# Optimization experiments

Measured on AMD Instinct MI355X. Metric: run time of the kernel, lower is better.

Reference implementation:

```python
"""Hybrid diffusion / flow-matching backbone: DEPTH interleaved layers over latent tokens with an un-noised context prefix.

Layer l uses token mixer (l mod 3): 0 = 2-D neighbourhood attention, 1 = bidirectional RG-LRU recurrent block, 2 = short gated convolution.
Every layer: macaron half-step SwiGLU -> token mixer -> macaron half-step SwiGLU. Each sub-layer is adaLN-modulated
(shift/scale/gate from SiLU(cond)) and followed by a DeepNorm post-LayerNorm: x <- LN(alpha*x + gate*f(mod(x))).
Latent tokens are modulated by c, context tokens by c_ctx; both streams use the same layer weights.

Inputs:  x (BATCH, SEQ, D_MODEL), c (BATCH, D_MODEL), ctx (BATCH, CTX_LEN, D_MODEL), c_ctx (D_MODEL,), plus weights.
Output:  latent stream (BATCH, SEQ, D_MODEL).
"""
import jax, jax.numpy as jnp
from jax import lax

D_MODEL = 1024
BATCH = 8
SEQ = 2048
DEPTH = 4

GRID_W = 64
CTX_LEN = 256
N_MIXERS = 3
N_NA = len(range(0, DEPTH, N_MIXERS))
N_LRU = len(range(1, DEPTH, N_MIXERS))
N_SC = len(range(2, DEPTH, N_MIXERS))
NA_HEADS = 16
NA_HEAD_DIM = D_MODEL // NA_HEADS
WIN_ROWS = 8
WIN_COLS = 16
D_RNN = 128 * ((4 * D_MODEL // 3 + 64) // 128)
LRU_BLOCKS = 16
LRU_BLOCK_W = D_RNN // LRU_BLOCKS
LRU_CONV_W = 4
LRU_C = 8.0
SC_CONV_W = 3
D_FF = 256 * ((8 * D_MODEL // 3 + 128) // 256)
N_MOD = 9
ALPHA = (2 * DEPTH) ** 0.25
BETA = (8 * DEPTH) ** -0.25
LN_EPS = 1e-5
NEG_INF = -1e30


def layer_norm(x, g, b):
    xf = x.astype(jnp.float32)
    mu = xf.mean(-1, keepdims=True)
    var = jnp.square(xf - mu).mean(-1, keepdims=True)
    return ((xf - mu) * lax.rsqrt(var + LN_EPS)).astype(x.dtype) * g + b


def modulation(cond, w, b):
    m = jax.nn.silu(cond) @ w + b
    return m.reshape(cond.shape[0], N_MOD, 1, D_MODEL)


def modulate(t, m, j):
    return t * (1 + m[:, 3 * j + 1]) + m[:, 3 * j]


def post_norm(t, m, j, y, g, b):
    return layer_norm(ALPHA * t + m[:, 3 * j + 2] * y, g, b)


def swiglu(h, w_in, w_out):
    g, u = jnp.split(h @ w_in, 2, axis=-1)
    return (jax.nn.silu(g) * u) @ w_out


def ffn_half(t, m, j, w_in, w_out, g, b):
    return post_norm(t, m, j, 0.5 * swiglu(modulate(t, m, j), w_in, w_out), g, b)


def dwconv_centred(u, w):
    k = w.shape[0]
    left = k // 2
    right = k - 1 - left
    return lax.conv_general_dilated(
        u, w[:, None, :].astype(u.dtype), window_strides=(1,), padding=[(left, right)],
        dimension_numbers=('NWC', 'WIO', 'NWC'), feature_group_count=u.shape[-1])


def na_mixer(h, hc, w_qkv, w_o, rpb, need_ctx):
    """Latent queries: one softmax over their clamped kr x 16 grid window (with 2-D relative bias) plus all context keys.
    Context queries: softmax over all context keys."""
    B, S, _ = h.shape
    L = hc.shape[1]
    rows = S // GRID_W
    kr = min(WIN_ROWS, rows)
    scale = NA_HEAD_DIM ** -0.5
    grid = (B, rows, GRID_W, NA_HEADS, NA_HEAD_DIM)
    q, k, v = [t.reshape(grid) for t in jnp.split(h @ w_qkv, 3, axis=-1)]
    kc, vc = [t.reshape(B, L, NA_HEADS, NA_HEAD_DIM) for t in jnp.split(hc @ w_qkv[:, D_MODEL:], 2, axis=-1)]

    col = jnp.arange(GRID_W)
    col_start = jnp.clip(col - WIN_COLS // 2, 0, GRID_W - WIN_COLS)
    kcol = col[None, :]
    col_in = (kcol >= col_start[:, None]) & (kcol < col_start[:, None] + WIN_COLS)
    dcol_idx = jnp.clip(kcol - col[:, None], 1 - WIN_COLS, WIN_COLS - 1) + WIN_COLS - 1

    def row_block(r):
        r0 = jnp.clip(r - kr // 2, 0, rows - kr)
        kb = lax.dynamic_slice_in_dim(k, r0, kr, axis=1)
        vb = lax.dynamic_slice_in_dim(v, r0, kr, axis=1)
        qr = lax.dynamic_index_in_dim(q, r, axis=1, keepdims=False)
        drow_idx = r0 + jnp.arange(kr) - r + WIN_ROWS - 1
        bias = rpb[:, drow_idx[None, :, None], dcol_idx[:, None, :]].astype(jnp.float32)
        s_loc = jnp.einsum('bqhd,bjkhd->bhqjk', qr, kb).astype(jnp.float32) * scale + bias
        s_loc = jnp.where(col_in[:, None, :], s_loc, NEG_INF)
        s_ctx = jnp.einsum('bqhd,blhd->bhql', qr, kc).astype(jnp.float32) * scale
        s = jnp.concatenate([s_loc.reshape(B, NA_HEADS, GRID_W, kr * GRID_W), s_ctx], axis=-1)
        p = jax.nn.softmax(s, axis=-1).astype(vb.dtype)
        p_loc = p[..., :kr * GRID_W].reshape(B, NA_HEADS, GRID_W, kr, GRID_W)
        p_ctx = p[..., kr * GRID_W:]
        return (jnp.einsum('bhqjk,bjkhd->bqhd', p_loc, vb)
                + jnp.einsum('bhql,blhd->bqhd', p_ctx, vc))

    o = lax.map(row_block, jnp.arange(rows))
    y = jnp.moveaxis(o, 0, 1).reshape(B, S, D_MODEL) @ w_o
    yc = None
    if need_ctx:
        qc = (hc @ w_qkv[:, :D_MODEL]).reshape(B, L, NA_HEADS, NA_HEAD_DIM)
        sc = jnp.einsum('bqhd,bkhd->bhqk', qc, kc).astype(jnp.float32) * scale
        pc = jax.nn.softmax(sc, axis=-1).astype(vc.dtype)
        yc = jnp.einsum('bhqk,bkhd->bqhd', pc, vc).reshape(B, L, D_MODEL) @ w_o
    return y, yc


def rglru_coeffs(u, w_g, b_g, lam):
    B, T, _ = u.shape
    ub = u.reshape(B, T, LRU_BLOCKS, LRU_BLOCK_W)
    gates = jnp.einsum('btnk,gnkj->gbtnj', ub, w_g).reshape(2, B, T, D_RNN) + b_g[:, None, None]
    gates = gates.astype(jnp.float32)
    r = jax.nn.sigmoid(gates[0])
    i = jax.nn.sigmoid(gates[1])
    log_a = -LRU_C * r * jax.nn.softplus(-lam.astype(jnp.float32))
    a = jnp.exp(log_a)
    b = jnp.sqrt(-jnp.expm1(2 * log_a)) * (i * u.astype(jnp.float32))
    return a, b


def linear_scan(a, b, reverse):
    def combine(e1, e2):
        a1, b1 = e1
        a2, b2 = e2
        return a1 * a2, a2 * b1 + b2
    return lax.associative_scan(combine, (a, b), axis=1, reverse=reverse)


def lru_mixer(h, hc, w_in, conv_w, conv_b, w_g, b_g, lam, w_out, need_ctx):
    """Griffin recurrent block, bidirectional: GeLU branch * (sum over directions of RG-LRU(conv4(W x))).
    Context runs its own scans; each latent scan starts from that direction's final context state."""
    gate_l, u_l = jnp.split(h @ w_in, 2, axis=-1)
    u_l = dwconv_centred(u_l, conv_w) + conv_b
    if need_ctx:
        gate_c, u_c = jnp.split(hc @ w_in, 2, axis=-1)
    else:
        u_c = hc @ w_in[:, D_RNN:]
    u_c = dwconv_centred(u_c, conv_w) + conv_b
    ys_l = []
    ys_c = []
    for d, rev in enumerate((False, True)):
        a_c, b_c = rglru_coeffs(u_c, w_g[d], b_g[d], lam[d])
        _, h_c = linear_scan(a_c, b_c, rev)
        h0 = h_c[:, 0] if rev else h_c[:, -1]
        a_l, b_l = rglru_coeffs(u_l, w_g[d], b_g[d], lam[d])
        a_cum, h_l = linear_scan(a_l, b_l, rev)
        ys_l.append(h_l + a_cum * h0[:, None])
        if need_ctx:
            ys_c.append(h_c)
    y = (jax.nn.gelu(gate_l) * (ys_l[0] + ys_l[1]).astype(h.dtype)) @ w_out
    yc = None
    if need_ctx:
        yc = (jax.nn.gelu(gate_c) * (ys_c[0] + ys_c[1]).astype(hc.dtype)) @ w_out
    return y, yc


def sc_mixer(h, hc, w_in, conv_w, w_out, need_ctx):
    """y = W_out(B * conv3(C * (W_in x))) on each sequence separately."""
    def one(t):
        bg, cg, u = jnp.split(t @ w_in, 3, axis=-1)
        return (bg * dwconv_centred(cg * u, conv_w)) @ w_out
    return one(h), (one(hc) if need_ctx else None)


def setup_inputs(seed: int = 0) -> dict:
    key = jax.random.key(seed)
    ks = jax.random.split(key, 24)
    f32 = jnp.float32

    def nrm(k, shape, scale):
        return jax.random.normal(k, shape, f32) * scale

    a_pow = jax.random.uniform(ks[18], (N_LRU, 2, D_RNN), f32, 0.9, 0.999)
    a_base = a_pow ** (1.0 / LRU_C)
    return {
        "x": nrm(ks[0], (BATCH, SEQ, D_MODEL), 1.0),
        "c": nrm(ks[1], (BATCH, D_MODEL), 1.0),
        "ctx": nrm(ks[2], (BATCH, CTX_LEN, D_MODEL), 1.0),
        "c_ctx": nrm(ks[3], (D_MODEL,), 1.0),
        "mod_w": nrm(ks[4], (DEPTH, D_MODEL, N_MOD * D_MODEL), 0.5 * D_MODEL ** -0.5),
        "mod_b": nrm(ks[5], (DEPTH, N_MOD * D_MODEL), 0.02),
        "ln_g": 1.0 + nrm(ks[6], (DEPTH, 3, D_MODEL), 0.02),
        "ln_b": nrm(ks[7], (DEPTH, 3, D_MODEL), 0.02),
        "ffn_w_in": nrm(ks[8], (DEPTH, 2, D_MODEL, 2 * D_FF), D_MODEL ** -0.5),
        "ffn_w_out": nrm(ks[9], (DEPTH, 2, D_FF, D_MODEL), BETA * D_FF ** -0.5),
        "na_w_qkv": nrm(ks[10], (N_NA, D_MODEL, 3 * D_MODEL), D_MODEL ** -0.5),
        "na_w_o": nrm(ks[11], (N_NA, D_MODEL, D_MODEL), BETA * D_MODEL ** -0.5),
        "na_rpb": nrm(ks[12], (N_NA, NA_HEADS, 2 * WIN_ROWS - 1, 2 * WIN_COLS - 1), 0.1),
        "lru_w_in": nrm(ks[13], (N_LRU, D_MODEL, 2 * D_RNN), D_MODEL ** -0.5),
        "lru_conv_w": nrm(ks[14], (N_LRU, LRU_CONV_W, D_RNN), LRU_CONV_W ** -0.5),
        "lru_conv_b": nrm(ks[15], (N_LRU, D_RNN), 0.02),
        "lru_w_gates": nrm(ks[16], (N_LRU, 2, 2, LRU_BLOCKS, LRU_BLOCK_W, LRU_BLOCK_W), LRU_BLOCK_W ** -0.5),
        "lru_b_gates": nrm(ks[17], (N_LRU, 2, 2, D_RNN), 0.02),
        "lru_lambda": jnp.log(a_base) - jnp.log1p(-a_base),
        "lru_w_out": nrm(ks[19], (N_LRU, D_RNN, D_MODEL), BETA * D_RNN ** -0.5),
        "sc_w_in": nrm(ks[20], (N_SC, D_MODEL, 3 * D_MODEL), D_MODEL ** -0.5),
        "sc_conv_w": nrm(ks[21], (N_SC, SC_CONV_W, D_MODEL), SC_CONV_W ** -0.5),
        "sc_w_out": nrm(ks[22], (N_SC, D_MODEL, D_MODEL), BETA * D_MODEL ** -0.5),
    }


def reference(x, c, ctx, c_ctx, mod_w, mod_b, ln_g, ln_b, ffn_w_in, ffn_w_out, na_w_qkv, na_w_o, na_rpb,
              lru_w_in, lru_conv_w, lru_conv_b, lru_w_gates, lru_b_gates, lru_lambda, lru_w_out,
              sc_w_in, sc_conv_w, sc_w_out):
    xc = ctx
    for l in range(DEPTH):
        kind = l % N_MIXERS
        idx = l // N_MIXERS
        ctx_out = l < DEPTH - 1
        ctx_in = ctx_out or kind != 2
        m = modulation(c, mod_w[l], mod_b[l])
        mc = modulation(c_ctx[None], mod_w[l], mod_b[l]) if ctx_in else None

        x = ffn_half(x, m, 0, ffn_w_in[l, 0], ffn_w_out[l, 0], ln_g[l, 0], ln_b[l, 0])
        if ctx_in:
            xc = ffn_half(xc, mc, 0, ffn_w_in[l, 0], ffn_w_out[l, 0], ln_g[l, 0], ln_b[l, 0])

        h = modulate(x, m, 1)
        hc = modulate(xc, mc, 1) if ctx_in else None
        if kind == 0:
            y, yc = na_mixer(h, hc, na_w_qkv[idx], na_w_o[idx], na_rpb[idx], ctx_out)
        elif kind == 1:
            y, yc = lru_mixer(h, hc, lru_w_in[idx], lru_conv_w[idx], lru_conv_b[idx], lru_w_gates[idx],
                              lru_b_gates[idx], lru_lambda[idx], lru_w_out[idx], ctx_out)
        else:
            y, yc = sc_mixer(h, hc, sc_w_in[idx], sc_conv_w[idx], sc_w_out[idx], ctx_out)
        x = post_norm(x, m, 1, y, ln_g[l, 1], ln_b[l, 1])

        x = ffn_half(x, m, 2, ffn_w_in[l, 1], ffn_w_out[l, 1], ln_g[l, 2], ln_b[l, 2])
        if ctx_out:
            xc = post_norm(xc, mc, 1, yc, ln_g[l, 1], ln_b[l, 1])
            xc = ffn_half(xc, mc, 2, ffn_w_in[l, 1], ffn_w_out[l, 1], ln_g[l, 2], ln_b[l, 2])
    return x
```

## Files before the change

kernel.hip:

```cpp
#include <hip/hip_runtime.h>
#include <hip/hip_cooperative_groups.h>
#include <cstdio>
#include <cstdint>
namespace cg = cooperative_groups;
namespace pg8 {
#define PG8_LAS __attribute__((address_space(3)))
typedef unsigned short bf16_t;
typedef short bf16x8 __attribute__((ext_vector_type(8)));
typedef float f32x4 __attribute__((ext_vector_type(4)));
typedef unsigned u32x4 __attribute__((ext_vector_type(4)));
constexpr int BM = 256, BK = 64, HALF = 128, HTB = HALF * BK * 2  , STAGE_BYTES = 8 * HTB, NXCD = 8, WGM = 8;

__host__ __device__ __forceinline__ int lds_byte(int r, int c) { const int st = (r >> 4) * 2 + (c >> 5), rr = r & 15, cc = c & 31, ob = rr * 64 + cc * 2; return st * 1024 + (ob ^ (((ob >> 9) & 1) << 5)); }
__host__ __device__ __forceinline__ void stage_rc(int b, int& R, int& C) { const int st = b / 1024, sb = b % 1024, swz = sb ^ (((sb >> 9) & 1) << 5); R = (st >> 1) * 16 + swz / 64; C = (st & 1) * 32 + (swz % 64) / 2; }
__host__ __device__ __forceinline__ int perm32(int rho) { const int n = rho >> 4, i = rho & 15; return 8 * (i >> 2) + 4 * n + (i & 3); }

struct Unit { int pm, pn; };
struct Gemm { const bf16_t* A; const bf16_t* Bt; int M, N, K; };

struct StaticOrder {
    int nM, nN, nwg, G, c;
    __host__ __device__ void init(int M, int N, int G_, int c_) { nM = M / BM; nN = N / BM; nwg = nM * nN; G = G_; c = c_; }
    __host__ __device__ bool next(int i, Unit& u) const {
        const long L = (long)i * G + c; if (L >= nwg) return false;
// ... 136 lines not shown
    S.a_ready(cur);
    if constexpr (SP2) {
        PG8_STAGE(PG8_SB(0, 0), cB, voffB); PG8_STAGE(PG8_SB(0, 1), cB + hstep, voffB); PG8_STAGE(PG8_SA(0, 0), cA, voffA); PG8_STAGE(PG8_SA(0, 1), cA + hstep, voffA);
        if (wr == 1) PG8_BAR;
        PG8_WAIT_V(2); PG8_BAR;
        PG8_STAGE(PG8_SB(1, 0), cB + kstep, voffB); PG8_STAGE(PG8_SA(1, 0), cA + kstep, voffA); PG8_STAGE(PG8_SB(1, 1), cB + hstep + kstep, voffB);
        PG8_WAIT_V(6); PG8_BAR;
    } else {
        PG8_STAGE(PG8_SB(0, 0), cB, voffB); PG8_STAGE(PG8_SA(0, 0), cA, voffA); PG8_STAGE(PG8_SB(0, 1), cB + hstep, voffB); PG8_STAGE(PG8_SA(0, 1), cA + hstep, voffA);
        if (wr == 1) PG8_BAR;
        PG8_WAIT_V(4); PG8_BAR;
        PG8_STAGE(PG8_SB(1, 0), cB + kstep, voffB); PG8_STAGE(PG8_SA(1, 0), cA + kstep, voffA); PG8_STAGE(PG8_SB(1, 1), cB + hstep + kstep, voffB);
        PG8_WAIT_V(6); PG8_BAR;
    }
    for (;;) {
        const bool has_next = S.next(ui + 1, nxt);
        const char* nA = has_next ? (const char*)g.A + (size_t)nxt.pm * tstep : cA; const char* nB = has_next ? (const char*)g.Bt + (size_t)nxt.pn * tstep : cB;
        for (int t = 0; t < nt; t += 2) {
            const bool last = (t == nt - 2);
            const char* a1 = cA + (size_t)(t + 1) * kstep;
            const char* a2 = last ? nA : cA + (size_t)(t + 2) * kstep; const char* b2 = last ? nB : cB + (size_t)(t + 2) * kstep;
            const char* a3 = a2 + kstep; const char* b3 = b2 + kstep;
            if (last && has_next) S.a_ready(nxt);
            if constexpr (SP2) {
            PG8_LDB(B0, 0, 0); PG8_LDB(B1, 0, 1); PG8_SCHED; PG8_LDA(At, 0, 0); PG8_STAGE(PG8_SA(1, 1), a1 + hstep, voffA);
            PG8_WAIT_V(8); PG8_WAIT_L(0); PG8_BAR; PG8_MMA(0, 0, At, B0); PG8_MMA(0, 1, At, B1); PG8_BAR; PG8_SCHED;
            PG8_LDA(At, 0, 1); PG8_STAGE(PG8_SB(0, 0), b2, voffB); PG8_STAGE(PG8_SB(0, 1), b2 + hstep, voffB); PG8_STAGE(PG8_SA(0, 0), a2, voffA);
            PG8_WAIT_V(8); PG8_WAIT_L(0); PG8_BAR; PG8_MMA(1, 0, At, B0); PG8_MMA(1, 1, At, B1); PG8_BAR; PG8_SCHED;
            PG8_LDB(B0, 1, 0); PG8_LDB(B1, 1, 1); PG8_SCHED; PG8_LDA(At, 1, 0); PG8_STAGE(PG8_SA(0, 1), a2 + hstep, voffA);
            PG8_WAIT_V(8); PG8_WAIT_L(0); PG8_BAR; PG8_MMA(0, 0, At, B0); PG8_MMA(0, 1, At, B1); PG8_BAR; PG8_SCHED;
            PG8_LDA(At, 1, 1); PG8_STAGE(PG8_SB(1, 0), b3, voffB); PG8_STAGE(PG8_SB(1, 1), b3 + hstep, voffB); PG8_STAGE(PG8_SA(1, 0), a3, voffA);
            PG8_WAIT_V(8); PG8_WAIT_L(0); PG8_BAR; PG8_MMA(1, 0, At, B0); PG8_MMA(1, 1, At, B1); PG8_BAR; PG8_SCHED;
            } else {
            PG8_LDB(B0, 0, 0); PG8_SCHED; PG8_LDA(At, 0, 0); PG8_STAGE(PG8_SA(1, 1), a1 + hstep, voffA);
            PG8_WAIT_L(8); PG8_BAR; PG8_WAIT_L(0); PG8_MMA(0, 0, At, B0); PG8_BAR; PG8_SCHED;
            PG8_LDB(B1, 0, 1); PG8_STAGE(PG8_SB(0, 0), b2, voffB);
            PG8_BAR; PG8_WAIT_L(0); PG8_MMA(0, 1, At, B1); PG8_BAR;
            PG8_LDA(At, 0, 1); PG8_STAGE(PG8_SA(0, 0), a2, voffA);
            PG8_BAR; PG8_WAIT_L(0); PG8_MMA(1, 0, At, B0); PG8_BAR; PG8_SCHED;
            PG8_STAGE(PG8_SB(0, 1), b2 + hstep, voffB);
            PG8_WAIT_V(6); PG8_BAR; PG8_MMA(1, 1, At, B1); PG8_BAR;
            PG8_LDB(B0, 1, 0); PG8_SCHED; PG8_LDA(At, 1, 0); PG8_STAGE(PG8_SA(0, 1), a2 + hstep, voffA);
            PG8_WAIT_L(8); PG8_BAR; PG8_WAIT_L(0); PG8_MMA(0, 0, At, B0); PG8_BAR; PG8_SCHED;
            PG8_LDB(B1, 1, 1); PG8_STAGE(PG8_SB(1, 0), b3, voffB);
            PG8_BAR; PG8_WAIT_L(0); PG8_MMA(0, 1, At, B1); PG8_BAR;
            PG8_LDA(At, 1, 1); PG8_STAGE(PG8_SA(1, 0), a3, voffA);
            PG8_BAR; PG8_WAIT_L(0); PG8_MMA(1, 0, At, B0); PG8_BAR; PG8_SCHED;
            PG8_STAGE(PG8_SB(1, 1), b3 + hstep, voffB);
            PG8_WAIT_V(6); PG8_BAR; PG8_MMA(1, 1, At, B1); PG8_BAR;
            }
        }
        if constexpr (ALIGN_EPI) { if (wr == 0) PG8_BAR; }
        if constexpr (!Epi::AFTER_DRAIN) { E(acc, cur, wr, wc, fr, fq); S.done(cur); }
        if (!has_next) break;
#pragma unroll
        for (int a = 0; a < 2; ++a)
#pragma unroll
            for (int b = 0; b < 2; ++b)
#pragma unroll
                for (int m = 0; m < 4; ++m)
#pragma unroll
                    for (int n = 0; n < 2; ++n) acc[a][b][m][n] = (f32x4){0.f, 0.f, 0.f, 0.f};
        cur = nxt; cA = nA; cB = nB; ++ui;
        if constexpr (ALIGN_EPI) { if (wr == 1) PG8_BAR; }
    }
    PG8_WAIT_V(0);
    if constexpr (!ALIGN_EPI) { if (wr == 0) PG8_BAR; }
    PG8_BAR;
    if constexpr (Epi::AFTER_DRAIN) { E.fused(acc, cur, wr, wc, fr, fq, lds, wid, lane); S.done(cur); }
#undef PG8_SA
#undef PG8_SB
#undef PG8_STAGE
#undef PG8_LDA
#undef PG8_LDB
#undef PG8_MMA
#undef PG8_WAIT_V
#undef PG8_WAIT_L
#undef PG8_BAR
#undef PG8_SCHED
}
}

#define LAS __attribute__((address_space(3)))
using pg8::bf16_t; using pg8::bf16x8; using pg8::f32x4; using pg8::u32x4; using pg8::u32x2; using pg8::cvt_pk_bf16;

constexpr int NBATCH = 8, SEQ = 2048, CTXL = 256;
constexpr int ML = NBATCH * SEQ, MC = NBATCH * CTXL, MT = ML + MC;
constexpr int DFF = 2816, DRNN = 1408, MODLD = 9216;
constexpr int LDS_BYTES = 131072;
constexpr float LOG2E = 1.4426950408889634f;

struct Params {
    const float *x, *c, *ctx, *c_ctx, *mod_w, *mod_b, *ln_g, *ln_b, *ffn_w_in, *ffn_w_out, *na_w_qkv, *na_w_o, *na_rpb,
                *lru_w_in, *lru_conv_w, *lru_conv_b, *lru_wg, *lru_bg, *lru_lam, *lru_w_out, *sc_w_in, *sc_conv_w, *sc_w_out;
    float* out;
    unsigned char* ws;
};

constexpr size_t SZ_FFN_IN = (size_t)5632 * 1024 * 2, SZ_FFN_OUT = (size_t)1024 * 2816 * 2;
constexpr size_t OFF_W_FFN_IN = 0;
constexpr size_t OFF_W_FFN_OUT = OFF_W_FFN_IN + 8 * SZ_FFN_IN;
constexpr size_t OFF_W_QK = OFF_W_FFN_OUT + 8 * SZ_FFN_OUT;
constexpr size_t OFF_W_V = OFF_W_QK + 2 * (size_t)2048 * 1024 * 2;
constexpr size_t OFF_W_O = OFF_W_V + 2 * (size_t)1024 * 1024 * 2;
constexpr size_t OFF_W_LIN = OFF_W_O + 2 * (size_t)1024 * 1024 * 2;
constexpr size_t OFF_W_LOUT = OFF_W_LIN + (size_t)2816 * 1024 * 2;
constexpr size_t OFF_W_SIN = OFF_W_LOUT + (size_t)1024 * 1408 * 2;
constexpr size_t OFF_W_SOUT = OFF_W_SIN + (size_t)3072 * 1024 * 2;
constexpr size_t OFF_W_G = OFF_W_SOUT + (size_t)1024 * 1024 * 2;
constexpr size_t OFF_MOD = OFF_W_G + (size_t)16 * 384 * 96 * 2;
constexpr size_t OFF_XZ = OFF_MOD + (size_t)4 * 9 * 9216 * 4;
constexpr size_t OFF_H = OFF_XZ + (size_t)MT * 1024 * 4;
constexpr size_t OFF_ACT = OFF_H + (size_t)MT * 1024 * 2;
constexpr size_t OFF_UCONV = OFF_ACT + (size_t)MT * 3072 * 2;
constexpr size_t OFF_LAB = OFF_UCONV + (size_t)MT * 1408 * 2 + 256;
constexpr size_t WS_END = OFF_LAB + 4 * (size_t)MT * 1408 * 2 + 256;

__device__ __forceinline__ float bf2f(unsigned v) { return __uint_as_float(v << 16); }
__device__ __forceinline__ float bflo(unsigned v) { return __uint_as_float(v << 16); }
__device__ __forceinline__ float bfhi(unsigned v) { return __uint_as_float(v & 0xffff0000u); }
__device__ __forceinline__ bf16_t f2bf(float v) { return (bf16_t)(cvt_pk_bf16(v, 0.f) & 0xffffu); }
__device__ __forceinline__ float wave_sum(float v) {
#pragma unroll
    for (int o = 1; o < 64; o <<= 1) v += __shfl_xor(v, o);
    return v;
}
__device__ __forceinline__ f32x4 mfma16(bf16x8 a, bf16x8 b, f32x4 c) { return __builtin_amdgcn_mfma_f32_16x16x32_bf16(a, b, c, 0, 0, 0); }

__device__ __forceinline__ void conv_tile(const float* src, int ld, int col0, int K, int N, int base, int Hh, bf16_t* dst, int tile, LAS float* fl, int tid) {
    const int ntn = N >> 7, kb = tile / ntn, nb = tile - kb * ntn, k0 = kb * 64, n0 = nb * 128;
    int sc;
    if (n0 < base) sc = n0; else { const int q = n0 - base, pn = q >> 8, bj = (q >> 7) & 1; sc = base + bj * Hh + 128 * pn; }
    sc += col0;
    const int nn2 = (tid & 63) * 2;
#pragma unroll
    for (int i = 0; i < 8; ++i) { const int kk = (tid >> 6) + 8 * i; const float2 v = *(const float2*)(src + (size_t)(k0 + kk) * ld + sc + nn2); fl[kk * 129 + nn2] = v.x; fl[kk * 129 + nn2 + 1] = v.y; }
    __syncthreads();
    const int kk2 = 2 * (tid & 31);
#pragma unroll
    for (int i = 0; i < 8; ++i) { const int nn = (tid >> 5) + 16 * i; const unsigned w = cvt_pk_bf16(fl[kk2 * 129 + nn], fl[(kk2 + 1) * 129 + nn]); *(unsigned*)(dst + (size_t)(n0 + nn) * K + k0 + kk2) = w; }
    __syncthreads();
}

__device__ __forceinline__ void ln_phase(float* XZ, bf16_t* H, float* out, const float* g, const float* b, const float* modn, bool is_final, int Mrows, int gw, int ngw, int lane) {
    for (int row = gw; row < Mrows; row += ngw) {
        const f32x4* zr = (const f32x4*)(XZ + (size_t)row * 1024) + lane;
        f32x4 v[4]; float s = 0.f;
#pragma unroll
        for (int j = 0; j < 4; ++j) { v[j] = zr[64 * j]; s += (v[j][0] + v[j][1]) + (v[j][2] + v[j][3]); }
        const float mean = wave_sum(s) * (1.0f / 1024.0f); float s2 = 0.f;
#pragma unroll
        for (int j = 0; j < 4; ++j) { v[j] = v[j] - mean; s2 += (v[j][0] * v[j][0] + v[j][1] * v[j][1]) + (v[j][2] * v[j][2] + v[j][3] * v[j][3]); }
        const float rstd = 1.0f / sqrtf(wave_sum(s2) * (1.0f / 1024.0f) + 1e-5f);
        const int mi = row < ML ? (row >> 11) : 8;
#pragma unroll
        for (int j = 0; j < 4; ++j) {
            const int col = 256 * j + 4 * lane;
            const f32x4 gg = *(const f32x4*)(g + col), bb = *(const f32x4*)(b + col);
            const f32x4 xv = v[j] * rstd * gg + bb;
            if (is_final) { *(f32x4*)(out + (size_t)row * 1024 + col) = xv; }
            else {
                *(f32x4*)(XZ + (size_t)row * 1024 + col) = xv;
                const f32x4 sh = *(const f32x4*)(modn + (size_t)mi * MODLD + col), sc = *(const f32x4*)(modn + (size_t)mi * MODLD + 1024 + col);
                const f32x4 hv = xv * (sc + 1.0f) + sh;
                u32x2 w; w.x = cvt_pk_bf16(hv[0], hv[1]); w.y = cvt_pk_bf16(hv[2], hv[3]);
                *(u32x2*)(H + (size_t)row * 1024 + col) = w;
            }
        }
    }
}

__device__ __forceinline__ void attn_phase(const bf16_t* QK, const bf16_t* VT, bf16_t* O, const float* rpb, bool need_ctx, LAS float* btab, int gw, int ngw, int lane) {
    const int fr = lane & 15, fq = lane >> 4;
    const int nunits = 4096 + (need_ctx ? 512 : 0);
    const float SC2 = 0.125f * LOG2E;
    for (int u = gw; u < nunits; u += ngw) {
        int b, h, r, r0, tq0, nloc;
        if (u < 4096) { r = u & 31; h = (u >> 5) & 15; b = u >> 9; r0 = min(max(r - 4, 0), 24); tq0 = b * SEQ + r * 64; nloc = 16; }
        else { const int v = u - 4096; const int qc4 = v & 3; h = (v >> 2) & 15; b = v >> 6; r = 0; r0 = 0; tq0 = ML + b * CTXL + qc4 * 64; nloc = 0; }
        const int tk0 = b * SEQ + r0 * 64, tc0 = ML + b * CTXL;
        asm volatile("s_waitcnt lgkmcnt(0)" ::: "memory");
        for (int i = lane; i < 465; i += 64) btab[i] = rpb[h * 465 + i] * LOG2E;
        asm volatile("s_waitcnt lgkmcnt(0)" ::: "memory");
        bf16x8 bq[4][2];
#pragma unroll
        for (int qt = 0; qt < 4; ++qt)
#pragma unroll
            for (int ks = 0; ks < 2; ++ks) bq[qt][ks] = *(const bf16x8*)(QK + (size_t)(tq0 + 16 * qt + fr) * 2048 + h * 64 + 32 * ks + 8 * fq);
        f32x4 oacc[4][4];
#pragma unroll
        for (int dt = 0; dt < 4; ++dt)
#pragma unroll
            for (int qt = 0; qt < 4; ++qt) oacc[dt][qt] = (f32x4){0.f, 0.f, 0.f, 0.f};
        float mrun[4], lsum[4];
#pragma unroll
        for (int qt = 0; qt < 4; ++qt) { mrun[qt] = -1e29f; lsum[qt] = 0.f; }
        const int nsteps = nloc + 8;
        for (int s = 0; s < nsteps; ++s) {
            const bool loc = s < nloc;
// ... 82 lines not shown
            for (int ks = 0; ks < 3; ++ks) bu[ks] = *(const bf16x8*)(UC + (size_t)(row0 + fr) * DRNN + nb * 88 + ks * 32 + fq * 8);
            f32x4 acc[4][6];
#pragma unroll
            for (int q = 0; q < 4; ++q)
#pragma unroll
                for (int jt = 0; jt < 6; ++jt) { f32x4 a = (f32x4){0.f, 0.f, 0.f, 0.f};
#pragma unroll
                    for (int ks = 0; ks < 3; ++ks) { const bf16x8 aw = *(const LAS bf16x8*)(lds + (q * 96 + 16 * jt + fr) * 208 + (ks * 32 + fq * 8) * 2); a = mfma16(aw, bu[ks], a); }
                    acc[q][jt] = a; }
#pragma unroll
            for (int jt = 0; jt < 6; ++jt) {
                if (jt < 5 || fq < 2) {
                    const int cl = 16 * jt + 4 * fq; const size_t off = (size_t)(row0 + fr) * DRNN + nb * 88 + cl;
                    const u32x2 ur = *(const u32x2*)(UC + off);
                    float uu[4]; uu[0] = bflo(ur.x); uu[1] = bfhi(ur.x); uu[2] = bflo(ur.y); uu[3] = bfhi(ur.y);
#pragma unroll
                    for (int d = 0; d < 2; ++d) {
                        float la[4], bb[4];
#pragma unroll
                        for (int j = 0; j < 4; ++j) {
                            const float gr = acc[2 * d][jt][j] + tab_b[(2 * d) * 96 + cl + j], gi = acc[2 * d + 1][jt][j] + tab_b[(2 * d + 1) * 96 + cl + j];
                            const float rr = pg8::fast_sigmoid(gr), ii = pg8::fast_sigmoid(gi);
                            const float l = -rr * tab_sp[d * 96 + cl + j];
                            const float a2 = __expf(2.0f * l);
                            la[j] = l; bb[j] = sqrtf(fmaxf(1.0f - a2, 0.f)) * ii * uu[j];
                        }
                        u32x2 w0, w1; w0.x = cvt_pk_bf16(la[0], la[1]); w0.y = cvt_pk_bf16(la[2], la[3]); w1.x = cvt_pk_bf16(bb[0], bb[1]); w1.y = cvt_pk_bf16(bb[2], bb[3]);
                        *(u32x2*)(LAB + (size_t)(2 * d) * MT * DRNN + off) = w0;
                        *(u32x2*)(LAB + (size_t)(2 * d + 1) * MT * DRNN + off) = w1;
                    }
                }
            }
        }
        __syncthreads();
    }
}

__device__ __forceinline__ int scan_row(int b, int p, bool rev) {
    if (!rev) return p < CTXL ? ML + b * CTXL + p : b * SEQ + (p - CTXL);
    return p < CTXL ? ML + b * CTXL + (CTXL - 1 - p) : b * SEQ + (SEQ - 1 - (p - CTXL));
}
template <bool P2, bool REV>
__device__ __forceinline__ void scan_chunk(const bf16_t* LA, const bf16_t* BB, const bf16_t* GATE, bf16_t* YF, bf16_t* YIN, int b, int ch, int p0, float& h, float& sl) {
    constexpr int NBT = 8;
    float laA[NBT], bbA[NBT], ggA[NBT], yfA[NBT], laB[NBT], bbB[NBT], ggB[NBT], yfB[NBT];
#define SC_LOAD(la, bb, gg, yf, t0) _Pragma("unroll") for (int i = 0; i < NBT; ++i) { const size_t o = (size_t)scan_row(b, p0 + (t0) + i, REV) * DRNN + ch; \
        la[i] = bf2f(LA[o]); bb[i] = bf2f(BB[o]); if (P2 && REV) { gg[i] = bf2f(GATE[o]); yf[i] = bf2f(YF[o]); } }
#define SC_COMP(la, bb, gg, yf, t0) _Pragma("unroll") for (int i = 0; i < NBT; ++i) { h = __expf(la[i]) * h + bb[i]; if (!P2) sl += la[i]; \
        if (P2) { const size_t o = (size_t)scan_row(b, p0 + (t0) + i, REV) * DRNN + ch; if (REV) YIN[o] = f2bf(gg[i] * (yf[i] + h)); else YF[o] = f2bf(h); } }
    SC_LOAD(laA, bbA, ggA, yfA, 0);
    for (int t0 = 0; t0 < 288; t0 += 2 * NBT) {
        SC_LOAD(laB, bbB, ggB, yfB, t0 + NBT);
        SC_COMP(laA, bbA, ggA, yfA, t0);
        if (t0 + 2 * NBT < 288) { SC_LOAD(laA, bbA, ggA, yfA, t0 + 2 * NBT); }
        SC_COMP(laB, bbB, ggB, yfB, t0 + NBT);
    }
#undef SC_LOAD
#undef SC_COMP
}
enum { OP_FFN_IN = 0, OP_FFN_OUT, OP_LN_FFN, OP_LN_MIX, OP_QK, OP_VT, OP_ATT, OP_NA_O, OP_LIN, OP_CONV4, OP_GATES, OP_SCAN, OP_LOUT, OP_SIN, OP_CONV3, OP_SOUT };
struct Op { int op, l, s, sync; };
__constant__ Op PROG[] = {
    {OP_FFN_IN, 0, 0, 1}, {OP_FFN_OUT, 0, 0, 1}, {OP_LN_FFN, 0, 0, 1},
    {OP_QK, 0, 0, 0}, {OP_VT, 0, 0, 1}, {OP_ATT, 0, 0, 1}, {OP_NA_O, 0, 0, 1}, {OP_LN_MIX, 0, 0, 1},
    {OP_FFN_IN, 0, 1, 1}, {OP_FFN_OUT, 0, 1, 1}, {OP_LN_FFN, 0, 1, 1},
    {OP_FFN_IN, 1, 0, 1}, {OP_FFN_OUT, 1, 0, 1}, {OP_LN_FFN, 1, 0, 1},
    {OP_LIN, 1, 0, 1}, {OP_CONV4, 1, 0, 1}, {OP_GATES, 1, 0, 1}, {OP_SCAN, 1, 0, 1}, {OP_LOUT, 1, 0, 1}, {OP_LN_MIX, 1, 0, 1},
    {OP_FFN_IN, 1, 1, 1}, {OP_FFN_OUT, 1, 1, 1}, {OP_LN_FFN, 1, 1, 1},
    {OP_FFN_IN, 2, 0, 1}, {OP_FFN_OUT, 2, 0, 1}, {OP_LN_FFN, 2, 0, 1},
    {OP_SIN, 2, 0, 1}, {OP_CONV3, 2, 0, 1}, {OP_SOUT, 2, 0, 1}, {OP_LN_MIX, 2, 0, 1},
    {OP_FFN_IN, 2, 1, 1}, {OP_FFN_OUT, 2, 1, 1}, {OP_LN_FFN, 2, 1, 1},
    {OP_FFN_IN, 3, 0, 1}, {OP_FFN_OUT, 3, 0, 1}, {OP_LN_FFN, 3, 0, 1},
    {OP_QK, 3, 0, 0}, {OP_VT, 3, 0, 1}, {OP_ATT, 3, 0, 1}, {OP_NA_O, 3, 0, 1}, {OP_LN_MIX, 3, 0, 1},
    {OP_FFN_IN, 3, 1, 1}, {OP_FFN_OUT, 3, 1, 1}, {OP_LN_FFN, 3, 1, 0},
};
constexpr int NPROG = sizeof(PROG) / sizeof(Op);

__global__ void __launch_bounds__(512, 2) fwd_kernel(Params p) {
    extern __shared__ __attribute__((aligned(16))) unsigned char smem[];
    cg::grid_group grid = cg::this_grid();
    LAS unsigned char* lds = (LAS unsigned char*)smem;
    const int G = gridDim.x, c = blockIdx.x;
    unsigned char* ws = p.ws;
    {
        const int tid = threadIdx.x;
        const int gtid = c * 512 + tid, ngt = G * 512;
        bf16_t* W_G = (bf16_t*)(ws + OFF_W_G); float* MOD = (float*)(ws + OFF_MOD);
        LAS float* fl = (LAS float*)lds;
        constexpr int NT = 8 * 704 + 8 * 352 + 2 * 256 + 2 * 128 + 2 * 128 + 352 + 176 + 384 + 128;
        for (int u = c; u < NT; u += G) {
            int r = u; const float* src; size_t doff; int ld, col0 = 0, K = 1024, N, base = 1 << 30, Hh = 0;
            if (r < 8 * 704) { const int j = r / 704; r -= j * 704; src = p.ffn_w_in + (size_t)j * 1024 * 5632; doff = OFF_W_FFN_IN + (size_t)j * SZ_FFN_IN; ld = 5632; N = 5632; base = 0; Hh = 2816; }
            else if ((r -= 8 * 704) < 8 * 352) { const int j = r / 352; r -= j * 352; src = p.ffn_w_out + (size_t)j * 2816 * 1024; doff = OFF_W_FFN_OUT + (size_t)j * SZ_FFN_OUT; ld = 1024; N = 1024; K = 2816; }
            else if ((r -= 8 * 352) < 2 * 256) { const int j = r / 256; r -= j * 256; src = p.na_w_qkv + (size_t)j * 1024 * 3072; doff = OFF_W_QK + (size_t)j * 2048 * 1024 * 2; ld = 3072; N = 2048; }
            else if ((r -= 2 * 256) < 2 * 128) { const int j = r / 128; r -= j * 128; src = p.na_w_qkv + (size_t)j * 1024 * 3072; doff = OFF_W_V + (size_t)j * 1024 * 1024 * 2; ld = 3072; N = 1024; col0 = 2048; }
            else if ((r -= 2 * 128) < 2 * 128) { const int j = r / 128; r -= j * 128; src = p.na_w_o + (size_t)j * 1024 * 1024; doff = OFF_W_O + (size_t)j * 1024 * 1024 * 2; ld = 1024; N = 1024; }
            else if ((r -= 2 * 128) < 352) { src = p.lru_w_in; doff = OFF_W_LIN; ld = 2816; N = 2816; }
            else if ((r -= 352) < 176) { src = p.lru_w_out; doff = OFF_W_LOUT; ld = 1024; N = 1024; K = 1408; }
            else if ((r -= 176) < 384) { src = p.sc_w_in; doff = OFF_W_SIN; ld = 3072; N = 3072; base = 1024; Hh = 1024; }
            else { r -= 384; src = p.sc_w_out; doff = OFF_W_SOUT; ld = 1024; N = 1024; }
            conv_tile(src, ld, col0, K, N, base, Hh, (bf16_t*)(ws + doff), r, fl, tid);
        }
        for (int i = gtid; i < 16 * 384 * 96; i += ngt) {
            const int k = i % 96, rj = (i / 96) % 384, nb = i / (96 * 384), q = rj / 96, j = rj - q * 96;
            float v = 0.f; if (j < 88 && k < 88) v = p.lru_wg[(((size_t)q * 16 + nb) * 88 + k) * 88 + j];
            W_G[i] = f2bf(v);
        }
        LAS float* scnd = (LAS float*)lds;
        LAS float* red = (LAS float*)(lds + 36864);
        __syncthreads();
        for (int i = tid; i < 9216; i += 512) { const float v = (i < 8192) ? p.c[i] : p.c_ctx[i - 8192]; scnd[i] = pg8::silu_f(v); }
        __syncthreads();
        for (int u = c; u < 576; u += G) {
            const int l = u / 144, n0 = (u - l * 144) * 64, col = tid & 63, kg = tid >> 6;
            const float* w = p.mod_w + (size_t)l * 1024 * MODLD + n0 + col;
            float a9[9];
#pragma unroll
            for (int i = 0; i < 9; ++i) a9[i] = 0.f;
#pragma unroll 8
            for (int k = kg * 128; k < kg * 128 + 128; ++k) { const float wv = w[(size_t)k * MODLD];
#pragma unroll
                for (int i = 0; i < 9; ++i) a9[i] += scnd[i * 1024 + k] * wv; }
#pragma unroll
            for (int i = 0; i < 9; ++i) red[(kg * 9 + i) * 64 + col] = a9[i];
            __syncthreads();
            for (int idx = tid; idx < 576; idx += 512) { const int i = idx >> 6, cc = idx & 63; float s = p.mod_b[l * MODLD + n0 + cc];
#pragma unroll
                for (int k2 = 0; k2 < 8; ++k2) s += red[(k2 * 9 + i) * 64 + cc];
                MOD[((size_t)l * 9 + i) * MODLD + n0 + cc] = s; }
            __syncthreads();
        }
    }
    grid.sync();
    {
        const int tid = threadIdx.x, wid = tid >> 6, lane = tid & 63;
        float* MOD = (float*)(ws + OFF_MOD); float* XZ = (float*)(ws + OFF_XZ); bf16_t* H = (bf16_t*)(ws + OFF_H);
        for (int row = c * 8 + wid; row < MT; row += G * 8) {
            const float* srow = row < ML ? p.x + (size_t)row * 1024 : p.ctx + (size_t)(row - ML) * 1024;
            const int mi = row < ML ? (row >> 11) : 8;
#pragma unroll
            for (int j = 0; j < 4; ++j) { const int col = 256 * j + 4 * lane; const f32x4 v = *(const f32x4*)(srow + col);
                *(f32x4*)(XZ + (size_t)row * 1024 + col) = v;
                const f32x4 sh = *(const f32x4*)(MOD + (size_t)mi * MODLD + col), sc = *(const f32x4*)(MOD + (size_t)mi * MODLD + 1024 + col);
                const f32x4 hv = v * (sc + 1.0f) + sh; u32x2 w; w.x = cvt_pk_bf16(hv[0], hv[1]); w.y = cvt_pk_bf16(hv[2], hv[3]);
                *(u32x2*)(H + (size_t)row * 1024 + col) = w; }
        }
    }
    grid.sync();

    for (int pc = 0; pc < NPROG; ++pc) {
        const int op = PROG[pc].op, l = PROG[pc].l, s = PROG[pc].s, dosync = PROG[pc].sync;
        int tidv = threadIdx.x; asm volatile("" : "+v"(tidv));
        const int tid = tidv, wid = tid >> 6, lane = tid & 63;
        const int gw = c * 8 + wid, ngw = G * 8, gtid = c * 512 + tid, ngt = G * 512;
        float* MOD = (float*)(ws + OFF_MOD); float* XZ = (float*)(ws + OFF_XZ);
        bf16_t* H = (bf16_t*)(ws + OFF_H); bf16_t* ACT = (bf16_t*)(ws + OFF_ACT); bf16_t* UCONV = (bf16_t*)(ws + OFF_UCONV); bf16_t* LAB = (bf16_t*)(ws + OFF_LAB);
        const float* MODL = MOD + (size_t)l * 9 * MODLD;
        const int Mff = (l == 3 && s == 1) ? ML : MT;
        const int Mmix = (l == 3) ? ML : MT;
        const int idx = l / 3;
        switch (op) {
        case OP_FFN_IN: case OP_SIN: {
            pg8::Gemm g; pg8::EpiPair E;
            if (op == OP_FFN_IN) { g = pg8::Gemm{H, (const bf16_t*)(ws + OFF_W_FFN_IN + (size_t)(l * 2 + s) * SZ_FFN_IN), Mff, 5632, 1024}; E = pg8::EpiPair{ACT, ACT, DFF, DFF, 0}; }
            else { g = pg8::Gemm{H, (const bf16_t*)(ws + OFF_W_SIN), MT, 3072, 1024}; E = pg8::EpiPair{ACT, ACT + (size_t)MT * 1024, 1024, 1024, 1}; }
            pg8::StaticOrder S; S.init(g.M, g.N, G, c);
            pg8::gemm_phase<pg8::EpiPair, pg8::StaticOrder, true, true>(lds, g, S, E);
        } break;
        case OP_QK: case OP_VT: case OP_LIN: {
            pg8::Gemm g; pg8::EpiSplit E; int cc = c;
            if (op == OP_QK) { g = pg8::Gemm{H, (const bf16_t*)(ws + OFF_W_QK + (size_t)idx * 2048 * 1024 * 2), MT, 2048, 1024}; E = pg8::EpiSplit{ACT, ACT, 1 << 30, 2048, 2048, 0}; }
            else if (op == OP_VT) { bf16_t* VT = ACT + (size_t)MT * 2048; g = pg8::Gemm{(const bf16_t*)(ws + OFF_W_V + (size_t)idx * 1024 * 1024 * 2), H, 1024, MT, 1024}; E = pg8::EpiSplit{VT, VT, 1 << 30, MT, MT, 0}; cc = (c + 192) % G; }
            else { g = pg8::Gemm{H, (const bf16_t*)(ws + OFF_W_LIN), MT, 2816, 1024}; E = pg8::EpiSplit{ACT, ACT + (size_t)MT * DRNN, DRNN, DRNN, DRNN, 1}; }
            pg8::StaticOrder S; S.init(g.M, g.N, G, cc);
            pg8::gemm_phase<pg8::EpiSplit, pg8::StaticOrder, true, true>(lds, g, S, E);
        } break;
        case OP_FFN_OUT: case OP_NA_O: case OP_LOUT: case OP_SOUT: {
            pg8::Gemm g; pg8::EpiRes E;
            if (op == OP_FFN_OUT) { g = pg8::Gemm{ACT, (const bf16_t*)(ws + OFF_W_FFN_OUT + (size_t)(l * 2 + s) * SZ_FFN_OUT), Mff, 1024, 2816}; E = pg8::EpiRes{XZ, MODL + (s == 0 ? 2 : 8) * 1024, 0.5f}; }
            else if (op == OP_NA_O) { g = pg8::Gemm{H, (const bf16_t*)(ws + OFF_W_O + (size_t)idx * 1024 * 1024 * 2), Mmix, 1024, 1024}; E = pg8::EpiRes{XZ, MODL + 5 * 1024, 1.0f}; }
            else if (op == OP_LOUT) { g = pg8::Gemm{UCONV, (const bf16_t*)(ws + OFF_W_LOUT), Mmix, 1024, DRNN}; E = pg8::EpiRes{XZ, MODL + 5 * 1024, 1.0f}; }
            else { g = pg8::Gemm{ACT + (size_t)2 * MT * 1024, (const bf16_t*)(ws + OFF_W_SOUT), Mmix, 1024, 1024}; E = pg8::EpiRes{XZ, MODL + 5 * 1024, 1.0f}; }
            pg8::StaticOrder S; S.init(g.M, g.N, G, c);
            pg8::gemm_phase<pg8::EpiRes, pg8::StaticOrder, true, true>(lds, g, S, E);
        } break;
        case OP_LN_FFN: {
            const bool fin = (l == 3 && s == 1);
            const int j3 = (s == 0) ? 0 : 2;
            const float* modn = fin ? MOD : ((s == 0) ? (MODL + 3 * 1024) : (MOD + (size_t)(l + 1) * 9 * MODLD));
            ln_phase(XZ, H, p.out, p.ln_g + (l * 3 + j3) * 1024, p.ln_b + (l * 3 + j3) * 1024, modn, fin, Mff, gw, ngw, lane);
        } break;
        case OP_LN_MIX: {
            ln_phase(XZ, H, p.out, p.ln_g + (l * 3 + 1) * 1024, p.ln_b + (l * 3 + 1) * 1024, MODL + 6 * 1024, false, Mmix, gw, ngw, lane);
        } break;
        case OP_ATT: {
            attn_phase(ACT, ACT + (size_t)MT * 2048, H, p.na_rpb + (size_t)idx * 16 * 465, l < 3, (LAS float*)lds + wid * 480, gw, ngw, lane);
        } break;
        case OP_CONV4: {
            const bf16_t* U = ACT + (size_t)MT * DRNN;
            for (int it = gtid; it < MT * 176; it += ngt) {
                const int row = it / 176, c0 = (it - row * 176) * 8;
                int sq, len; if (row < ML) { sq = row & 2047; len = SEQ; } else { sq = (row - ML) & 255; len = CTXL; }
                float a8[8];
                { const f32x4 b0 = *(const f32x4*)(p.lru_conv_b + c0), b1 = *(const f32x4*)(p.lru_conv_b + c0 + 4);
                  a8[0] = b0[0]; a8[1] = b0[1]; a8[2] = b0[2]; a8[3] = b0[3]; a8[4] = b1[0]; a8[5] = b1[1]; a8[6] = b1[2]; a8[7] = b1[3]; }
#pragma unroll
                for (int k = 0; k < 4; ++k) { const int t = sq + k - 2;
                    if (t >= 0 && t < len) { const u32x4 uv = *(const u32x4*)(U + (size_t)(row + k - 2) * DRNN + c0);
                        const f32x4 w0 = *(const f32x4*)(p.lru_conv_w + k * DRNN + c0), w1 = *(const f32x4*)(p.lru_conv_w + k * DRNN + c0 + 4);
                        a8[0] += w0[0] * bflo(uv.x); a8[1] += w0[1] * bfhi(uv.x); a8[2] += w0[2] * bflo(uv.y); a8[3] += w0[3] * bfhi(uv.y);
                        a8[4] += w1[0] * bflo(uv.z); a8[5] += w1[1] * bfhi(uv.z); a8[6] += w1[2] * bflo(uv.w); a8[7] += w1[3] * bfhi(uv.w); } }
                u32x4 o; o.x = cvt_pk_bf16(a8[0], a8[1]); o.y = cvt_pk_bf16(a8[2], a8[3]); o.z = cvt_pk_bf16(a8[4], a8[5]); o.w = cvt_pk_bf16(a8[6], a8[7]);
                *(u32x4*)(UCONV + (size_t)row * DRNN + c0) = o;
            }
        } break;
        case OP_GATES: {
            lru_gates_phase(UCONV, (const bf16_t*)(ws + OFF_W_G), p.lru_bg, p.lru_lam, LAB, lds, c, G, tid);
        } break;
        case OP_SCAN: {
            bf16_t* GATE = ACT; bf16_t* U = ACT + (size_t)MT * DRNN;
            LAS float* SA = (LAS float*)lds; LAS float* SB = SA + 512;
            const size_t PL = (size_t)MT * DRNN;
            for (int item = c; item < 176; item += G) {
                const int b = item / 22, ch = (item - b * 22) * 64 + lane, p0 = wid * 288;
                {
                    float hl = 0.f, sl = 0.f;
                    scan_chunk<false, false>(LAB, LAB + PL, GATE, U, UCONV, b, ch, p0, hl, sl);
                    SA[wid * 64 + lane] = sl; SB[wid * 64 + lane] = hl;
                    __syncthreads();
                    float h = 0.f;
                    for (int k = 0; k < wid; ++k) h = __expf(SA[k * 64 + lane]) * h + SB[k * 64 + lane];
                    __syncthreads();
                    scan_chunk<true, false>(LAB, LAB + PL, GATE, U, UCONV, b, ch, p0, h, sl);
                    __syncthreads();
                }
                {
                    float hl = 0.f, sl = 0.f;
                    scan_chunk<false, true>(LAB + 2 * PL, LAB + 3 * PL, GATE, U, UCONV, b, ch, p0, hl, sl);
                    SA[wid * 64 + lane] = sl; SB[wid * 64 + lane] = hl;
                    __syncthreads();
                    float h = 0.f;
                    for (int k = 0; k < wid; ++k) h = __expf(SA[k * 64 + lane]) * h + SB[k * 64 + lane];
                    __syncthreads();
                    scan_chunk<true, true>(LAB + 2 * PL, LAB + 3 * PL, GATE, U, UCONV, b, ch, p0, h, sl);
                    __syncthreads();
                }
            }
        } break;
        case OP_CONV3: {
            const bf16_t* BG = ACT; const bf16_t* PP = ACT + (size_t)MT * 1024; bf16_t* YIN = ACT + (size_t)2 * MT * 1024;
            for (int it = gtid; it < MT * 128; it += ngt) {
                const int row = it >> 7, c0 = (it & 127) * 8;
                int sq, len; if (row < ML) { sq = row & 2047; len = SEQ; } else { sq = (row - ML) & 255; len = CTXL; }
                float a8[8];
#pragma unroll
                for (int i = 0; i < 8; ++i) a8[i] = 0.f;
#pragma unroll
                for (int k = 0; k < 3; ++k) { const int t = sq + k - 1;
                    if (t >= 0 && t < len) { const u32x4 uv = *(const u32x4*)(PP + (size_t)(row + k - 1) * 1024 + c0);
                        const f32x4 w0 = *(const f32x4*)(p.sc_conv_w + k * 1024 + c0), w1 = *(const f32x4*)(p.sc_conv_w + k * 1024 + c0 + 4);
                        a8[0] += w0[0] * bflo(uv.x); a8[1] += w0[1] * bfhi(uv.x); a8[2] += w0[2] * bflo(uv.y); a8[3] += w0[3] * bfhi(uv.y);
                        a8[4] += w1[0] * bflo(uv.z); a8[5] += w1[1] * bfhi(uv.z); a8[6] += w1[2] * bflo(uv.w); a8[7] += w1[3] * bfhi(uv.w); } }
                const u32x4 bv = *(const u32x4*)(BG + (size_t)row * 1024 + c0);
                u32x4 o; o.x = cvt_pk_bf16(a8[0] * bflo(bv.x), a8[1] * bfhi(bv.x)); o.y = cvt_pk_bf16(a8[2] * bflo(bv.y), a8[3] * bfhi(bv.y));
                o.z = cvt_pk_bf16(a8[4] * bflo(bv.z), a8[5] * bfhi(bv.z)); o.w = cvt_pk_bf16(a8[6] * bflo(bv.w), a8[7] * bfhi(bv.w));
                *(u32x4*)(YIN + (size_t)row * 1024 + c0) = o;
            }
        } break;
        default: break;
        }
        if (dosync) grid.sync();
    }
}

extern "C" void kernel_launch(void* const* d_in, const int* in_sizes, int n_in, void* d_out, int out_size, void* d_ws, size_t ws_size, hipStream_t stream) {
    static int grid_blocks = 0;
    if (grid_blocks == 0) {
        if (n_in != 23 || ws_size < WS_END) { fprintf(stderr, "kernel_launch: need 23 inputs and %zu bytes of workspace (got %d, %zu)\n", (size_t)WS_END, n_in, ws_size); grid_blocks = -1; return; }
        int dev = 0, cus = 0, per_cu = 0;
        (void)hipGetDevice(&dev);
        (void)hipDeviceGetAttribute(&cus, hipDeviceAttributeMultiprocessorCount, dev);
        if (hipFuncSetAttribute((const void*)fwd_kernel, hipFuncAttributeMaxDynamicSharedMemorySize, LDS_BYTES) != hipSuccess) { fprintf(stderr, "kernel_launch: hipFuncSetAttribute failed\n"); grid_blocks = -1; return; }
        (void)hipOccupancyMaxActiveBlocksPerMultiprocessor(&per_cu, (const void*)fwd_kernel, 512, LDS_BYTES);
        if (per_cu < 1) { fprintf(stderr, "kernel_launch: occupancy query returned %d\n", per_cu); per_cu = 1; }
        (void)hipGetLastError();
        grid_blocks = cus * per_cu;
    }
    if (grid_blocks < 0) return;
    Params p{};
    const float** pp = (const float**)&p;
    for (int i = 0; i < 23; ++i) pp[i] = (const float*)d_in[i];
    p.out = (float*)d_out; p.ws = (unsigned char*)d_ws;
    void* args[] = {&p};
    hipError_t e = hipLaunchCooperativeKernel((const void*)fwd_kernel, dim3(grid_blocks), dim3(512), args, LDS_BYTES, stream);
    if (e != hipSuccess) fprintf(stderr, "cooperative launch failed: %s (grid %d)\n", hipGetErrorString(e), grid_blocks);
}
```

Before: 6.055 ms.

## Replace cooperative grid.sync with hierarchical per-XCD atomic barrier

Replaces the cooperative-groups grid barrier between program ops with a custom two-level barrier. Workgroups first arrive on a per-XCD counter, and the last arrival on each XCD then joins a top-level counter across XCDs. The goal is to cut barrier latency and global atomic contention across the many syncs in the persistent kernel. The barrier relies on relaxed atomics with explicit fences, spin loops with a timeout escape, and 64 extra bytes of LDS. This adds correctness risk, and the LDS bump could affect occupancy.

After: 5.173 ms. 14.6% less time.

```diff
diff --git a/kernel.hip b/kernel.hip
--- a/kernel.hip
+++ b/kernel.hip
@@ -242,12 +242,80 @@
 }
 
 #define LAS __attribute__((address_space(3)))
+#define XB_TMO      128
+#define XB_XCNT(j)  (256  + 64 * (j))
+#define XB_XSUB(j)  (1280 + 64 * (j))
+#define XB_XGEN(j)  (2304 + 64 * (j))
+#define XB_TOP      3328
+#define XB_TOPGEN   3392
+#define XCD_BAR_WORDS 3456
+#define XB_SPIN_CAP (1u << 23)
+
+__device__ __forceinline__ unsigned xb_ld(unsigned* p)              { return __hip_atomic_load(p, __ATOMIC_RELAXED, __HIP_MEMORY_SCOPE_AGENT); }
+__device__ __forceinline__ unsigned xb_add(unsigned* p, unsigned v) { return __hip_atomic_fetch_add(p, v, __ATOMIC_RELAXED, __HIP_MEMORY_SCOPE_AGENT); }
+__device__ __forceinline__ unsigned xb_xcc_id() { return (unsigned)__builtin_amdgcn_s_getreg((3 << 11) | 20) & 0xFu; }
+#define XB_SPIN(cond, bar) do { unsigned _sp = 0; while (cond) { __builtin_amdgcn_s_sleep(1); \
+    if ((++_sp & 255u) == 0u) { if (xb_ld(&(bar)[XB_TMO])) break; if (_sp > XB_SPIN_CAP) { atomicAdd(&(bar)[XB_TMO], 1u); break; } } } } while (0)
+
+struct XcdBarrier {
+    unsigned* bar; unsigned x;
+    volatile LAS unsigned* st;
+};
+
+__device__ __forceinline__ XcdBarrier xcd_barrier_post(unsigned* bar, volatile LAS unsigned* st) {
+    XcdBarrier b; b.bar = bar; b.x = xb_xcc_id(); b.st = st;
+    if (threadIdx.x == 0) (void)xb_add(&bar[XB_XCNT(b.x)], 1u);
+    return b;
+}
+__device__ __forceinline__ void xcd_barrier_complete(unsigned* bar, unsigned x, unsigned& nloc, unsigned& nx) {
+    const unsigned G = gridDim.x * gridDim.y * gridDim.z;
+    unsigned sum, cnt, mine, sp = 0u;
+    for (;;) {
+        sum = 0u; cnt = 0u; mine = 0u;
+#pragma unroll
+        for (unsigned j = 0; j < 16; ++j) { const unsigned c = xb_ld(&bar[XB_XCNT(j)]); sum += c; cnt += (c > 0u) ? 1u : 0u; mine = (j == x) ? c : mine; }
+        if (sum == G) break;
+        __builtin_amdgcn_s_sleep(1);
+        if ((++sp & 255u) == 0u) { if (xb_ld(&bar[XB_TMO])) break; if (sp > XB_SPIN_CAP) { atomicAdd(&bar[XB_TMO], 1u); break; } }
+    }
+    nloc = mine > 0u ? mine : 1u; nx = cnt > 0u ? cnt : 1u;
+}
+
+__device__ __forceinline__ void xcd_barrier(const XcdBarrier& b) {
+    asm volatile("s_waitcnt vmcnt(0)" ::: "memory");
+    __syncthreads();
+    if (threadIdx.x == 0) {
+        unsigned* bar = b.bar;
+        __builtin_amdgcn_s_waitcnt(0);
+        unsigned nloc = b.st[0], nx = b.st[1];
+        if (nloc == 0u) { xcd_barrier_complete(bar, b.x, nloc, nx); b.st[0] = nloc; b.st[1] = nx; }
+        const unsigned old = xb_add(&bar[XB_XSUB(b.x)], 1u);
+        const unsigned gen = old / nloc;
+        if (old + 1u == (gen + 1u) * nloc) {
+            __builtin_amdgcn_fence(__ATOMIC_RELEASE, "agent");
+            asm volatile("s_waitcnt vmcnt(0)" ::: "memory");
+            const unsigned og = xb_add(&bar[XB_TOP], 1u);
+            const unsigned tg = og / nx;
+            if (og + 1u == (tg + 1u) * nx) xb_add(&bar[XB_TOPGEN], 1u);
+            else XB_SPIN(xb_ld(&bar[XB_TOPGEN]) == tg, bar);
+            __builtin_amdgcn_fence(__ATOMIC_ACQUIRE, "agent");
+            xb_add(&bar[XB_XGEN(b.x)], 1u);
+            asm volatile("s_waitcnt vmcnt(0)" ::: "memory");
+        } else {
+            XB_SPIN(xb_ld(&bar[XB_XGEN(b.x)]) == gen, bar);
+            __builtin_amdgcn_fence(__ATOMIC_ACQUIRE, "agent");
+            asm volatile("s_waitcnt vmcnt(0)" ::: "memory");
+        }
+    }
+    __syncthreads();
+}
+
 using pg8::bf16_t; using pg8::bf16x8; using pg8::f32x4; using pg8::u32x4; using pg8::u32x2; using pg8::cvt_pk_bf16;
 
 constexpr int NBATCH = 8, SEQ = 2048, CTXL = 256;
 constexpr int ML = NBATCH * SEQ, MC = NBATCH * CTXL, MT = ML + MC;
 constexpr int DFF = 2816, DRNN = 1408, MODLD = 9216;
-constexpr int LDS_BYTES = 131072;
+constexpr int LDS_BYTES = 131072 + 64;
 constexpr float LOG2E = 1.4426950408889634f;
 
 struct Params {
@@ -274,7 +342,8 @@
 constexpr size_t OFF_ACT = OFF_H + (size_t)MT * 1024 * 2;
 constexpr size_t OFF_UCONV = OFF_ACT + (size_t)MT * 3072 * 2;
 constexpr size_t OFF_LAB = OFF_UCONV + (size_t)MT * 1408 * 2 + 256;
-constexpr size_t WS_END = OFF_LAB + 4 * (size_t)MT * 1408 * 2 + 256;
+constexpr size_t OFF_BAR = OFF_LAB + 4 * (size_t)MT * 1408 * 2 + 256;
+constexpr size_t WS_END = OFF_BAR + (size_t)XCD_BAR_WORDS * 4 + 256;
 
 __device__ __forceinline__ float bf2f(unsigned v) { return __uint_as_float(v << 16); }
 __device__ __forceinline__ float bflo(unsigned v) { return __uint_as_float(v << 16); }
@@ -523,6 +592,11 @@
     LAS unsigned char* lds = (LAS unsigned char*)smem;
     const int G = gridDim.x, c = blockIdx.x;
     unsigned char* ws = p.ws;
+    unsigned* bar = (unsigned*)(ws + OFF_BAR);
+    volatile LAS unsigned* xst = (volatile LAS unsigned*)(lds + 131072);
+    if (c == 0) for (int i = threadIdx.x; i < XCD_BAR_WORDS; i += 512) __hip_atomic_store(&bar[i], 0u, __ATOMIC_RELAXED, __HIP_MEMORY_SCOPE_AGENT);
+    if (threadIdx.x == 0) { xst[0] = 0u; xst[1] = 0u; }
+    __syncthreads();
     {
         const int tid = threadIdx.x;
         const int gtid = c * 512 + tid, ngt = G * 512;
@@ -573,6 +647,7 @@
         }
     }
     grid.sync();
+    const XcdBarrier xb = xcd_barrier_post(bar, xst);
     {
         const int tid = threadIdx.x, wid = tid >> 6, lane = tid & 63;
         float* MOD = (float*)(ws + OFF_MOD); float* XZ = (float*)(ws + OFF_XZ); bf16_t* H = (bf16_t*)(ws + OFF_H);
@@ -587,7 +662,7 @@
                 *(u32x2*)(H + (size_t)row * 1024 + col) = w; }
         }
     }
-    grid.sync();
+    xcd_barrier(xb);
 
     for (int pc = 0; pc < NPROG; ++pc) {
         const int op = PROG[pc].op, l = PROG[pc].l, s = PROG[pc].s, dosync = PROG[pc].sync;
@@ -710,7 +785,7 @@
         } break;
         default: break;
         }
-        if (dosync) grid.sync();
+        if (dosync) xcd_barrier(xb);
     }
 }
 
```
